# Kernel optimization log

Measured on AMD Instinct MI355X. Metric: run time of the kernel, lower is better.

## Reference

```python
"""Hybrid bidirectional encoder trunk: 4 interleaved post-norm DeepNorm layers.

Layer i uses token mixer (i mod 3): 0 -> chunked gMLP spatial gating (A),
1 -> grouped 2-D Fourier mixing (B), 2 -> multi-scale centred pooling (C).
Each token mixer is followed by a dense squared-ReLU MLP. Residual update per
sub-layer: x <- LayerNorm(alpha * x + f(x)), alpha = (2*DEPTH)^(1/4).

Inputs: x (BATCH, SEQ, D_MODEL) float32, plus per-layer parameters stacked
along a leading axis (per mixer type or per layer). Output: (BATCH, SEQ, D_MODEL).
"""
import jax, jax.numpy as jnp
from jax import lax

D_MODEL = 1024
BATCH = 16
SEQ = 4096
DEPTH = 4

N_MIXERS = 3
D_FF = 4 * D_MODEL
DEEPNORM_ALPHA = (2.0 * DEPTH) ** 0.25
DEEPNORM_BETA = (8.0 * DEPTH) ** -0.25
LN_EPS = 1e-5

A_CHUNK = 128
A_WIDTH = D_MODEL
A_GROUPS = 8
A_GROUP_DIM = A_WIDTH // A_GROUPS

B_GROUPS = 4
B_GROUP_DIM = D_MODEL // B_GROUPS

POOL_WINDOWS = (2, 4, 8, 16)
C_GROUPS = len(POOL_WINDOWS)
C_GROUP_DIM = D_MODEL // C_GROUPS

N_A = (DEPTH + 2) // 3
N_B = (DEPTH + 1) // 3
N_C = DEPTH // 3


def _layer_norm(x, g, b):
    xf = x.astype(jnp.float32)
    mu = jnp.mean(xf, axis=-1, keepdims=True)
    var = jnp.mean(jnp.square(xf - mu), axis=-1, keepdims=True)
    return ((xf - mu) * lax.rsqrt(var + LN_EPS) * g + b).astype(x.dtype)


def _centred_window_mean(z, w):
    """Mean over positions [t - w//2, t - w//2 + w) clipped to the sequence,
    divided by the number of valid positions. z: (B, S, C)."""
    b, s, c = z.shape
    zf = z.astype(jnp.float32)
    cs = jnp.concatenate([jnp.zeros((b, 1, c), jnp.float32), jnp.cumsum(zf, axis=1)], axis=1)
    t = jnp.arange(s)
    lo = jnp.clip(t - w // 2, 0, s)
    hi = jnp.clip(t - w // 2 + w, 0, s)
    window_sum = jnp.take(cs, hi, axis=1) - jnp.take(cs, lo, axis=1)
    count = (hi - lo).astype(jnp.float32)[None, :, None]
    return (window_sum / count).astype(z.dtype)


def spatial_gating_mixer(x, w_in, ln_g, ln_b, w_s, b_s, w_out):
    """gMLP spatial gating over chunks of A_CHUNK positions, one full (unmasked)
    A_CHUNK x A_CHUNK position-mixing matrix per channel group."""
    bsz, s, _ = x.shape
    z = jax.nn.gelu(x @ w_in)
    u, v = jnp.split(z, 2, axis=-1)
    v = _layer_norm(v, ln_g, ln_b)
    v = v.reshape(bsz, s // A_CHUNK, A_CHUNK, A_GROUPS, A_GROUP_DIM)
    mixed = jnp.einsum('gqp,bnpgd->bnqgd', w_s, v) + b_s.T[None, None, :, :, None]
    out = u * mixed.reshape(bsz, s, A_WIDTH)
    return out @ w_out


def fourier_mixer(x, w_in, ln_g, ln_b, w_out):
    """Per channel group: real part of the orthonormal 2-D DFT over
    (positions, group channels) of the group-normalised projected input."""
    bsz, s, _ = x.shape
    z = (x @ w_in).reshape(bsz, s, B_GROUPS, B_GROUP_DIM)
    z = _layer_norm(z, ln_g, ln_b)
    f = jnp.fft.fft2(z.astype(jnp.float32), axes=(1, 3), norm="ortho").real
    return f.astype(x.dtype).reshape(bsz, s, D_MODEL) @ w_out


def multiscale_pool_mixer(x, w_in, w_grp, scale, w_out):
    """Four channel groups: centred window mean (2/4/8/16) minus the token,
    per-group linear map, per-channel scale."""
    bsz, s, _ = x.shape
    z = (x @ w_in).reshape(bsz, s, C_GROUPS, C_GROUP_DIM)
    pooled = jnp.stack(
        [_centred_window_mean(z[:, :, g], w) - z[:, :, g] for g, w in enumerate(POOL_WINDOWS)],
        axis=2)
    mixed = jnp.einsum('bsgc,gcd->bsgd', pooled, w_grp).reshape(bsz, s, D_MODEL) * scale
    return mixed @ w_out


def squared_relu_mlp(x, w1, b1, w2, b2):
    h = jnp.square(jax.nn.relu(x @ w1 + b1))
    return h @ w2 + b2


def setup_inputs(seed: int = 0) -> dict:
    key = jax.random.key(seed)
    ks = iter(jax.random.split(key, 32))

    def normal(shape, scale):
        return jax.random.normal(next(ks), shape, jnp.float32) * scale

    def gain(shape):
        return 1.0 + normal(shape, 0.05)

    d, f = D_MODEL, D_FF
    return {
        "x": normal((BATCH, SEQ, d), 1.0),
        "ln1_g": gain((DEPTH, d)),
        "ln1_b": normal((DEPTH, d), 0.02),
        "ffn_w1": normal((DEPTH, d, f), d ** -0.5),
        "ffn_b1": normal((DEPTH, f), 0.02),
        "ffn_w2": normal((DEPTH, f, d), DEEPNORM_BETA * f ** -0.5),
        "ffn_b2": normal((DEPTH, d), 0.02),
        "ln2_g": gain((DEPTH, d)),
        "ln2_b": normal((DEPTH, d), 0.02),
        "a_w_in": normal((N_A, d, 2 * A_WIDTH), d ** -0.5),
        "a_ln_g": gain((N_A, A_WIDTH)),
        "a_ln_b": normal((N_A, A_WIDTH), 0.02),
        "a_w_s": normal((N_A, A_GROUPS, A_CHUNK, A_CHUNK), A_CHUNK ** -0.5),
        "a_b_s": gain((N_A, A_GROUPS, A_CHUNK)),
        "a_w_out": normal((N_A, A_WIDTH, d), DEEPNORM_BETA * A_WIDTH ** -0.5),
        "b_w_in": normal((N_B, d, d), d ** -0.5),
        "b_ln_g": gain((N_B, B_GROUPS, B_GROUP_DIM)),
        "b_ln_b": normal((N_B, B_GROUPS, B_GROUP_DIM), 0.02),
        "b_w_out": normal((N_B, d, d), DEEPNORM_BETA * d ** -0.5),
        "c_w_in": normal((N_C, d, d), d ** -0.5),
        "c_w_grp": normal((N_C, C_GROUPS, C_GROUP_DIM, C_GROUP_DIM), C_GROUP_DIM ** -0.5),
        "c_scale": gain((N_C, d)),
        "c_w_out": normal((N_C, d, d), DEEPNORM_BETA * d ** -0.5),
    }


def reference(x, ln1_g, ln1_b, ffn_w1, ffn_b1, ffn_w2, ffn_b2, ln2_g, ln2_b,
              a_w_in, a_ln_g, a_ln_b, a_w_s, a_b_s, a_w_out,
              b_w_in, b_ln_g, b_ln_b, b_w_out,
              c_w_in, c_w_grp, c_scale, c_w_out):
    for i in range(DEPTH):
        kind, j = i % N_MIXERS, i // N_MIXERS
        if kind == 0:
            y = spatial_gating_mixer(x, a_w_in[j], a_ln_g[j], a_ln_b[j], a_w_s[j], a_b_s[j], a_w_out[j])
        elif kind == 1:
            y = fourier_mixer(x, b_w_in[j], b_ln_g[j], b_ln_b[j], b_w_out[j])
        else:
            y = multiscale_pool_mixer(x, c_w_in[j], c_w_grp[j], c_scale[j], c_w_out[j])
        x = _layer_norm(DEEPNORM_ALPHA * x + y, ln1_g[i], ln1_b[i])
        y = squared_relu_mlp(x, ffn_w1[i], ffn_b1[i], ffn_w2[i], ffn_b2[i])
        x = _layer_norm(DEEPNORM_ALPHA * x + y, ln2_g[i], ln2_b[i])
    return x
```

## Files before the change

kernel.hip:

```cpp
#include <hip/hip_runtime.h>
#include <hip/hip_cooperative_groups.h>
#include <cstdio>
namespace cg = cooperative_groups;

#define LAS __attribute__((address_space(3)))
typedef unsigned short bf16_t;
typedef short bf16x8 __attribute__((ext_vector_type(8)));
typedef float f32x4 __attribute__((ext_vector_type(4)));
typedef float f32x2 __attribute__((ext_vector_type(2)));
typedef unsigned u32x4 __attribute__((ext_vector_type(4)));
typedef unsigned u32x2 __attribute__((ext_vector_type(2)));

constexpr int MT = 65536, DM = 1024, FF = 4096, SEQ = 4096;
constexpr float ALPHA = 1.681792830507429f;
constexpr float LN_EPS = 1e-5f;
constexpr int NTHREADS = 512;
constexpr int LDS_STAGE = 131072;
constexpr int LDS_SPF = LDS_STAGE + 8256 + 2048;
constexpr int LDS_VEC = LDS_SPF + 8192;
constexpr int LDS_BYTES = LDS_VEC + 3072;
#ifndef FFN_NCH
#define FFN_NCH 4
#endif
#ifndef PHMASK
// ... 130 lines not shown
            __builtin_amdgcn_fence(__ATOMIC_ACQUIRE, "agent");
            asm volatile("s_waitcnt vmcnt(0)" ::: "memory");
        }
    }
    __syncthreads();
}

__device__ __forceinline__ int lds_byte(int r, int c) { const int st = (r >> 4) * 2 + (c >> 5), rr = r & 15, cc = c & 31, ob = rr * 64 + cc * 2; return st * 1024 + (ob ^ (((ob >> 9) & 1) << 5)); }
__device__ __forceinline__ void stage_rc(int b, int& R, int& C) { const int st = b / 1024, sb = b % 1024, swz = sb ^ (((sb >> 9) & 1) << 5); R = (st >> 1) * 16 + swz / 64; C = (st & 1) * 32 + (swz % 64) / 2; }
__device__ __forceinline__ int perm32(int rho) { const int n = rho >> 4, i = rho & 15; return 8 * (i >> 2) + 4 * n + (i & 3); }

struct Unit { int pm, pn; };
__device__ __forceinline__ bool unit_next(int i, int nM, int nN, int G, int c, Unit& u) {
    const int nwg = nM * nN;
    const long L = (long)i * G + c; if (L >= nwg) return false;
    int wgid = (int)L; { const int q = nwg / NXCD, r = nwg % NXCD, xcd = wgid % NXCD, off = wgid / NXCD; wgid = (xcd < r ? xcd * (q + 1) : r * (q + 1) + (xcd - r) * q) + off; }
    const int nig = WGM * nN, gid = wgid / nig, fm = gid * WGM, gsz = (nM - fm) < WGM ? (nM - fm) : WGM;
    u.pm = fm + ((wgid % nig) % gsz); u.pn = (wgid % nig) / gsz; return true;
}
template <int GM> __device__ __forceinline__ void unit_off(const Unit& u, int lda, int ldb, size_t& ao, size_t& bo, size_t& bo1) {
    if (GM == 0) { ao = (size_t)u.pm * 256 * lda * 2; bo = (size_t)u.pn * 256 * ldb * 2; }
    if (GM == 1) { ao = (size_t)u.pm * 256 * lda * 2; const int b = u.pn >> 4, j = u.pn & 15;
        bo = ((size_t)(b * 4096 + 1 + 128 * j) * ldb + (size_t)(u.pm >> 1) * 256) * 2; bo1 = ((size_t)(b * 4096 + 3968 - 128 * j) * ldb + (size_t)(u.pm >> 1) * 256) * 2; }
    if (GM == 2) { ao = (size_t)(u.pm & 15) * 256 * lda * 2; bo = ((size_t)(u.pm >> 4) * 1024 + (size_t)u.pn * 128) * ldb * 2; bo1 = bo + 4096; }
    if (GM == 3) { ao = ((size_t)u.pm * 256 * lda + (size_t)u.pn * 256) * 2; bo = (size_t)u.pn * 256 * ldb * 2; }
    if (GM != 1 && GM != 2) bo1 = bo + (size_t)HALF * ldb * 2;
}

template <int GM, bool REV = false, class Epi>
__device__ __forceinline__ void gemm_phase(LAS unsigned char* lds, int wave_id, const bf16_t* Ab, const bf16_t* Bb, int lda, int ldb, int K, int nM, int nN, const Epi& E) {
    unsigned z_ = 0u; asm volatile("" : "+v"(z_));   int tid_ = wave_id * 64 + (int)__builtin_amdgcn_mbcnt_hi(~0u, __builtin_amdgcn_mbcnt_lo(~0u, z_));
    const int tid = tid_, wid = __builtin_amdgcn_readfirstlane(tid >> 6), lane = tid & 63, wr = wid >> 2, wc = wid & 3, fr = lane & 15, fq = lane >> 4;
    const int nt = K / BK; const int G = gridDim.x, cblk = blockIdx.x;
    constexpr bool MIR = (GM == 1);
    unsigned voffA, voffB, voffBm;
    { int R, C; stage_rc(tid * 16, R, C); const int Rb = (R & ~31) + perm32(R & 31);
        voffA = (unsigned)(R * lda + C) * 2u; voffB = (unsigned)(Rb * ldb + C) * 2u; voffBm = (unsigned)((127 - Rb) * ldb + C) * 2u; }
    const long r64A = (long)64 * lda * 2, r64B = (long)64 * ldb * 2;
    const size_t kstep = (size_t)(BK * 2);
    const size_t hstepA = (size_t)HALF * lda * 2, hstepB = (GM == 2) ? (size_t)4096 : (size_t)HALF * ldb * 2;
    constexpr bool SKIPX = (GM == 2);
    const unsigned ldsw = (unsigned)wid * 1024u;
    const int aoff = lds_byte(wr * 64 + fr, fq * 8), boff = lds_byte(wc * 32 + fr, fq * 8);
#define PG8_SA(b, h) (((b) * 2 + (h)) * HTB)
#define PG8_SB(b, h) ((4 + (b) * 2 + (h)) * HTB)
#define PG8_STAGE_(bufoff, gbase, voff, r64) do { _Pragma("unroll") for (int _i = 0; _i < 2; ++_i) { const char* g_ = (const char*)(gbase) + (long)_i * (r64); asm volatile("" : "+s"(g_));   \
        __builtin_amdgcn_global_load_lds((const unsigned*)(g_ + (voff)), (LAS unsigned*)(lds + (bufoff) + ldsw + _i * 8192), 16, 0, 0); } } while (0)
#define PG8_STAGE(bufoff, gbase, voff) PG8_STAGE_##voff(bufoff, gbase)
#define PG8_STAGE_voffA(bufoff, gbase) PG8_STAGE_(bufoff, gbase, voffA, r64A)
#define PG8_STAGE_voffB(bufoff, gbase) PG8_STAGE_(bufoff, gbase, voffB, r64B)
#define PG8_STAGEB1(bufoff, gbase) do { if (MIR) PG8_STAGE_(bufoff, gbase, voffBm, -r64B); else PG8_STAGE_(bufoff, gbase, voffB, r64B); } while (0)
#define PG8_LDA(dst, b, h) do { _Pragma("unroll") for (int m = 0; m < 4; ++m) _Pragma("unroll") for (int k = 0; k < 2; ++k) dst[m][k] = *(const LAS bf16x8*)(lds + PG8_SA(b, h) + aoff + m * 2048 + k * 1024); } while (0)
#define PG8_LDB(dst, b, h) do { _Pragma("unroll") for (int n = 0; n < 2; ++n) _Pragma("unroll") for (int k = 0; k < 2; ++k) dst[n][k] = *(const LAS bf16x8*)(lds + PG8_SB(b, h) + boff + n * 2048 + k * 1024); } while (0)
#define PG8_MMA(ai, bj, At, Bt) do { __builtin_amdgcn_s_setprio(1); _Pragma("unroll") for (int m = 0; m < 4; ++m) _Pragma("unroll") for (int n = 0; n < 2; ++n) _Pragma("unroll") for (int k = 0; k < 2; ++k) \
        acc[ai][bj][m][n] = __builtin_amdgcn_mfma_f32_16x16x32_bf16(Bt[n][k], At[m][k], acc[ai][bj][m][n], 0, 0, 0); __builtin_amdgcn_s_setprio(0); } while (0)
#define PG8_WAIT_V(n) asm volatile("s_waitcnt vmcnt(" #n ")" ::: "memory")
#define PG8_WAIT_L(n) asm volatile("s_waitcnt lgkmcnt(" #n ")" ::: "memory")
#define PG8_BAR __builtin_amdgcn_s_barrier()
#define PG8_SCHED __builtin_amdgcn_sched_barrier(0)
    Unit cur, nxt; int ui = 0;
#define PG8_RI(i) (REV ? ((nM * nN + G - 1) / G - 1 - (i)) : (i))
    (void)unit_next(PG8_RI(0), nM, nN, G, cblk, cur);
    f32x4 acc[2][2][4][2];
#pragma unroll
    for (int a = 0; a < 2; ++a)
#pragma unroll
        for (int b = 0; b < 2; ++b)
#pragma unroll
            for (int m = 0; m < 4; ++m)
#pragma unroll
                for (int n = 0; n < 2; ++n) acc[a][b][m][n] = (f32x4){0.f, 0.f, 0.f, 0.f};
    bf16x8 At[4][2], B0[2][2], B1[2][2];
    size_t ao, bo, bo1; unit_off<GM>(cur, lda, ldb, ao, bo, bo1);
    const char* cA = (const char*)Ab + ao; const char* cB = (const char*)Bb + bo; const char* cB1 = (const char*)Bb + bo1;
    PG8_STAGE(PG8_SB(0, 0), cB, voffB); PG8_STAGE(PG8_SA(0, 0), cA, voffA); PG8_STAGEB1(PG8_SB(0, 1), cB1); PG8_STAGE(PG8_SA(0, 1), cA + hstepA, voffA);
    if (wr == 1) PG8_BAR;
    PG8_WAIT_V(4); PG8_BAR;
    PG8_STAGE(PG8_SB(1, 0), cB + kstep, voffB); PG8_STAGE(PG8_SA(1, 0), cA + kstep, voffA); PG8_STAGEB1(PG8_SB(1, 1), cB1 + kstep);
    PG8_WAIT_V(6); PG8_BAR;
    for (;;) {
        const bool has_next = (!REV || ui + 1 < (nM * nN + G - 1) / G) && unit_next(PG8_RI(ui + 1), nM, nN, G, cblk, nxt);
        const char* nA = cA; const char* nB = cB; const char* nB1 = cB1;
        if (has_next) { unit_off<GM>(nxt, lda, ldb, ao, bo, bo1); nA = (const char*)Ab + ao; nB = (const char*)Bb + bo; nB1 = (const char*)Bb + bo1; }
#pragma unroll 1
        for (int t = 0; t < nt; t += 2) {
            const bool last = (t == nt - 2);
            if (Epi::SPF) { if (last) {
                const char* sp_ = (const char*)E.spf_src() + (size_t)cur.pm * 8192 + (size_t)wid * 1024; asm volatile("" : "+s"(sp_));
                const unsigned lo_ = (unsigned)__builtin_amdgcn_mbcnt_hi(~0u, __builtin_amdgcn_mbcnt_lo(~0u, 0u)) * 16u;
                __builtin_amdgcn_global_load_lds((const unsigned*)(sp_ + lo_), (LAS unsigned*)(lds + LDS_SPF + ldsw), 16, 0, 0); } }
            if (Epi::TPF) { if (last) {
                const int b_ = cur.pn >> 4, j_ = cur.pn & 15;
                const size_t t0_ = (wid < 4) ? (size_t)(b_ * 4096 + 1 + 128 * j_) : (size_t)(b_ * 4096 + 3968 - 128 * j_);
                const char* sp_ = (const char*)E.spf_src() + t0_ * 32 + (size_t)(wid & 3) * 1024; asm volatile("" : "+s"(sp_));
                const unsigned lo_ = (unsigned)__builtin_amdgcn_mbcnt_hi(~0u, __builtin_amdgcn_mbcnt_lo(~0u, 0u)) * 16u;
                __builtin_amdgcn_global_load_lds((const unsigned*)(sp_ + lo_), (LAS unsigned*)(lds + LDS_SPF + ldsw), 16, 0, 0); } }
            if (Epi::NVEC > 0) { if (last) {
                const unsigned lo4_ = (unsigned)__builtin_amdgcn_mbcnt_hi(~0u, __builtin_amdgcn_mbcnt_lo(~0u, 0u)) * 4u;
                const size_t vo_ = ((size_t)E.vec_off(cur.pm, cur.pn) + (size_t)(wid & 3) * 64) * 4;
#define PG8_VEC(k_) do { const char* vp_ = (const char*)E.vec_src(k_) + vo_; asm volatile("" : "+s"(vp_)); \
                    __builtin_amdgcn_global_load_lds((const unsigned*)(vp_ + lo4_), (LAS unsigned*)(lds + LDS_VEC + (k_) * 1024 + (wid & 3) * 256), 4, 0, 0); } while (0)
                if (wid < 4) { PG8_VEC(0); if (Epi::NVEC > 2) PG8_VEC(2); }
                else { if (Epi::NVEC > 1) PG8_VEC(1); }
#undef PG8_VEC
            } }
            const char* a1 = cA + (size_t)(t + 1) * kstep;
            const char* a2 = last ? nA : cA + (size_t)(t + 2) * kstep; const char* b2 = last ? nB : cB + (size_t)(t + 2) * kstep;
            const char* a3 = a2 + kstep; const char* b3 = b2 + kstep;
            const char* b2h = MIR ? (last ? nB1 : cB1 + (size_t)(t + 2) * kstep) : b2 + hstepB; const char* b3h = b2h + kstep;
            PG8_LDB(B0, 0, 0); PG8_SCHED; PG8_LDA(At, 0, 0); PG8_STAGE(PG8_SA(1, 1), a1 + hstepA, voffA);
            PG8_WAIT_L(8); PG8_BAR; PG8_WAIT_L(0); PG8_MMA(0, 0, At, B0); PG8_BAR; PG8_SCHED;
            PG8_LDB(B1, 0, 1); PG8_STAGE(PG8_SB(0, 0), b2, voffB);
            PG8_BAR; PG8_WAIT_L(0); if (!SKIPX) PG8_MMA(0, 1, At, B1); PG8_BAR;
            PG8_LDA(At, 0, 1); PG8_STAGE(PG8_SA(0, 0), a2, voffA);
            PG8_BAR; PG8_WAIT_L(0); if (!SKIPX) PG8_MMA(1, 0, At, B0); PG8_BAR; PG8_SCHED;
            PG8_STAGEB1(PG8_SB(0, 1), b2h);
            PG8_WAIT_V(6); PG8_BAR; PG8_MMA(1, 1, At, B1); PG8_BAR;
            PG8_LDB(B0, 1, 0); PG8_SCHED; PG8_LDA(At, 1, 0); PG8_STAGE(PG8_SA(0, 1), a2 + hstepA, voffA);
            PG8_WAIT_L(8); PG8_BAR; PG8_WAIT_L(0); PG8_MMA(0, 0, At, B0); PG8_BAR; PG8_SCHED;
            PG8_LDB(B1, 1, 1); PG8_STAGE(PG8_SB(1, 0), b3, voffB);
            PG8_BAR; PG8_WAIT_L(0); if (!SKIPX) PG8_MMA(0, 1, At, B1); PG8_BAR;
            PG8_LDA(At, 1, 1); PG8_STAGE(PG8_SA(1, 0), a3, voffA);
            PG8_BAR; PG8_WAIT_L(0); if (!SKIPX) PG8_MMA(1, 0, At, B0); PG8_BAR; PG8_SCHED;
            PG8_STAGEB1(PG8_SB(1, 1), b3h);
            PG8_WAIT_V(6); PG8_BAR; PG8_MMA(1, 1, At, B1); PG8_BAR;
        }
        if constexpr (!Epi::AFTER_DRAIN) { int pm_ = cur.pm, pn_ = cur.pn, ln_ = lane;
          asm volatile("" : "+s"(pm_), "+s"(pn_), "+v"(ln_));
          E(acc, pm_, pn_, wr, wc, ln_ & 15, ln_ >> 4, lds + LDS_STAGE); }
        if (!has_next) break;
#pragma unroll
        for (int a = 0; a < 2; ++a)
#pragma unroll
            for (int b = 0; b < 2; ++b)
#pragma unroll
                for (int m = 0; m < 4; ++m)
#pragma unroll
                    for (int n = 0; n < 2; ++n) acc[a][b][m][n] = (f32x4){0.f, 0.f, 0.f, 0.f};
        cur = nxt; cA = nA; cB = nB; cB1 = nB1; ++ui;
    }
    PG8_WAIT_V(0);
    if (wr == 0) PG8_BAR;
    PG8_BAR;
    if constexpr (Epi::AFTER_DRAIN) { int pm_ = cur.pm, pn_ = cur.pn, ln_ = lane;
        asm volatile("" : "+s"(pm_), "+s"(pn_), "+v"(ln_));
        E(acc, pm_, pn_, wid, wr, wc, ln_ & 15, ln_ >> 4, lds + LDS_STAGE); }
#undef PG8_SA
#undef PG8_SB
#undef PG8_STAGE
#undef PG8_STAGE_
#undef PG8_STAGE_voffA
#undef PG8_STAGE_voffB
#undef PG8_STAGEB1
#undef PG8_LDA
#undef PG8_LDB
#undef PG8_MMA
#undef PG8_WAIT_V
#undef PG8_WAIT_L
#undef PG8_BAR
#undef PG8_SCHED
#undef PG8_RI
}


template <int ACT, int STATS, bool FOLD> struct EpiAct {
    static constexpr bool TPF = false, AFTER_DRAIN = false, SPF = FOLD; static constexpr int NVEC = FOLD ? 2 : 0;
    __device__ __forceinline__ const float* spf_src() const { return ST; }
    __device__ __forceinline__ const float* vec_src(int k) const { return k ? cb : c1; }
    __device__ __forceinline__ int vec_off(int pm, int pn) const { return pn * 256; }
    bf16_t* O; int ldc; const float* ST; const float* c1; const float* cb; float* STO;
    __device__ __forceinline__ void operator()(const f32x4 (&acc)[2][2][4][2], int pm, int pn, int wr, int wc, int fr, int fq, LAS unsigned char* xl) const {
        const int urow0 = pm * BM + wr * 64, ucol0 = pn * BM + wc * 32;
        const unsigned lst = (unsigned)(fr * ldc + fq * 8) * 2u;
        constexpr bool fold = FOLD;
        f32x4 vc1[2][2], vcb[2][2];
#pragma unroll
        for (int bj = 0; bj < 2; ++bj)
#pragma unroll
            for (int n = 0; n < 2; ++n) {
                const int vo = (wc * 32 + bj * HALF + n * 4 + fq * 8) * 4;
                vc1[bj][n] = fold ? *(const LAS f32x4*)(xl + (LDS_VEC - LDS_STAGE) + vo) : (f32x4){0.f, 0.f, 0.f, 0.f};
                vcb[bj][n] = fold ? *(const LAS f32x4*)(xl + (LDS_VEC - LDS_STAGE) + 1024 + vo) : (f32x4){0.f, 0.f, 0.f, 0.f}; }
        const bool dostats = (STATS == 1) || (STATS == 2 && pn >= 4);
        const int slot = (STATS == 2 ? (pn - 4) : pn);
#pragma unroll
        for (int ai = 0; ai < 2; ++ai)
#pragma unroll
            for (int m = 0; m < 4; ++m) {
                const int urow = urow0 + ai * HALF + m * 16;
// ... 10 lines not shown
                        for (int j = 0; j < 4; ++j) { v0[j] = gelu_tanh(v0[j]); v1[j] = gelu_tanh(v1[j]); } }
                    if (ACT == 2) {
#pragma unroll
                        for (int j = 0; j < 4; ++j) { v0[j] = fmaxf(v0[j], 0.f); v1[j] = fmaxf(v1[j], 0.f); }
                        v0 = v0 * v0; v1 = v1 * v1; }
                    if (STATS != 0) {
                        s += ((v0[0] + v0[1]) + (v0[2] + v0[3])) + ((v1[0] + v1[1]) + (v1[2] + v1[3]));
                        q += ((v0[0] * v0[0] + v0[1] * v0[1]) + (v0[2] * v0[2] + v0[3] * v0[3])) + ((v1[0] * v1[0] + v1[1] * v1[1]) + (v1[2] * v1[2] + v1[3] * v1[3])); }
                    u32x4 w; w.x = pk2(v0[0], v0[1]); w.y = pk2(v0[2], v0[3]); w.z = pk2(v1[0], v1[1]); w.w = pk2(v1[2], v1[3]);
                    *UP(u32x4, O, ((size_t)urow * ldc + ucol0 + bj * HALF) * 2, lst) = w;
                }
                if (STATS != 0) {
                    if (dostats) {
                        const int ln = fq * 16 + fr; s += shx(s, ln, 16); s += shx(s, ln, 32); q += shx(q, ln, 16); q += shx(q, ln, 32);
                        if (fq == 0) *(LAS f32x2*)(xl + (ai * HALF + wr * 64 + m * 16 + fr) * 32 + wc * 8) = (f32x2){s, q};
                    } }
                asm volatile("" ::: "memory");
            }
        if (STATS != 0) { if (dostats) stats_publish(xl, STO, pm, slot, wr, wc, fr, fq); }
    }
};

template <bool RAW, bool BIAS, bool F32> struct EpiRes {
    static constexpr bool TPF = false, AFTER_DRAIN = false, SPF = !RAW; static constexpr int NVEC = RAW ? 0 : (BIAS ? 3 : 2);
    __device__ __forceinline__ const float* spf_src() const { return STp; }
    __device__ __forceinline__ const float* vec_src(int k) const { return k == 0 ? g : (k == 1 ? b : bias); }
    __device__ __forceinline__ int vec_off(int pm, int pn) const { return pn * 256; }
    const float* xraw; const bf16_t* tprev; const float* STp; const float* g; const float* b; const float* bias;
    bf16_t* O; float* Of; float* STO;
    __device__ __forceinline__ void operator()(const f32x4 (&acc)[2][2][4][2], int pm, int pn, int wr, int wc, int fr, int fq, LAS unsigned char* xl) const {
        const int urow0 = pm * BM + wr * 64, ucol0 = pn * BM + wc * 32;
        const unsigned l16 = (unsigned)(fr * DM + fq * 8) * 2u, l32 = (unsigned)(fr * DM + fq * 8) * 4u;
        constexpr bool raw = RAW;
        f32x4 vg[2][2], vb[2][2];
#pragma unroll
        for (int bj = 0; bj < 2; ++bj)
#pragma unroll
            for (int n = 0; n < 2; ++n) {
                const int vo = (wc * 32 + bj * HALF + n * 4 + fq * 8) * 4;
                vg[bj][n] = raw ? (f32x4){1.f, 1.f, 1.f, 1.f} : *(const LAS f32x4*)(xl + (LDS_VEC - LDS_STAGE) + vo);
                vb[bj][n] = raw ? (f32x4){0.f, 0.f, 0.f, 0.f} : ALPHA * *(const LAS f32x4*)(xl + (LDS_VEC - LDS_STAGE) + 1024 + vo);
                if (BIAS) vb[bj][n] += *(const LAS f32x4*)(xl + (LDS_VEC - LDS_STAGE) + 2048 + vo); }
        constexpr int LA = RAW ? 1 : 2;
        u32x4 tq[8][2]; f32x4 xq[8][2][2];
#define RES_ISSUE(r_) do { const int ai_ = (r_) >> 2, m_ = (r_) & 3; _Pragma("unroll") for (int bj = 0; bj < 2; ++bj) { \
            const size_t uo_ = (size_t)(urow0 + ai_ * HALF + m_ * 16) * DM + ucol0 + bj * HALF; \
            if (raw) { xq[r_][bj][0] = *UP(const f32x4, xraw, uo_ * 4, l32); xq[r_][bj][1] = *UP(const f32x4, xraw, uo_ * 4 + 16, l32); } \
// ... 12 lines not shown
                    const size_t uoff = (size_t)(urow0 + ai * HALF + m * 16) * DM + ucol0 + bj * HALF;
                    f32x4 r0, r1;
                    if (raw) { r0 = xq[r][bj][0]; r1 = xq[r][bj][1]; }
                    else { const u32x4 w = tq[r][bj];
                        r0 = (f32x4){bf_lo(w.x), bf_hi(w.x), bf_lo(w.y), bf_hi(w.y)}; r1 = (f32x4){bf_lo(w.z), bf_hi(w.z), bf_lo(w.w), bf_hi(w.w)}; }
                    const float ars = ALPHA * rstd;
                    const f32x4 v0 = (r0 - mu) * ars * vg[bj][0] + (acc[ai][bj][m][0] + vb[bj][0]);
                    const f32x4 v1 = (r1 - mu) * ars * vg[bj][1] + (acc[ai][bj][m][1] + vb[bj][1]);
                    s += ((v0[0] + v0[1]) + (v0[2] + v0[3])) + ((v1[0] + v1[1]) + (v1[2] + v1[3]));
                    q += ((v0[0] * v0[0] + v0[1] * v0[1]) + (v0[2] * v0[2] + v0[3] * v0[3])) + ((v1[0] * v1[0] + v1[1] * v1[1]) + (v1[2] * v1[2] + v1[3] * v1[3]));
                    if (F32) { *UP(f32x4, Of, uoff * 4, l32) = v0; *UP(f32x4, Of, uoff * 4 + 16, l32) = v1; }
                    else { u32x4 w; w.x = pk2(v0[0], v0[1]); w.y = pk2(v0[2], v0[3]); w.z = pk2(v1[0], v1[1]); w.w = pk2(v1[2], v1[3]); *UP(u32x4, O, uoff * 2, l16) = w; }
                }
                const int ln = fq * 16 + fr; s += shx(s, ln, 16); s += shx(s, ln, 32); q += shx(q, ln, 16); q += shx(q, ln, 32);
                if (fq == 0) *(LAS f32x2*)(xl + (ai * HALF + wr * 64 + m * 16 + fr) * 32 + wc * 8) = (f32x2){s, q};
                asm volatile("" ::: "memory");
            }
#undef RES_ISSUE
        stats_publish(xl, STO, pm, pn, wr, wc, fr, fq);
    }
};

struct EpiFinal {
    static constexpr bool TPF = false, AFTER_DRAIN = true, SPF = true; static constexpr int NVEC = 3;
    __device__ __forceinline__ const float* spf_src() const { return STp; }
    __device__ __forceinline__ const float* vec_src(int k) const { return k == 0 ? g : (k == 1 ? b : bias); }
    __device__ __forceinline__ int vec_off(int pm, int pn) const { return pn * 256; }
    const bf16_t* tprev; const float* STp; const float* g; const float* b; const float* bias; const float* g2; const float* b2;
    float* Of; unsigned long long* xbuf; unsigned* cnt;
    __device__ __forceinline__ void operator()(f32x4 (&acc)[2][2][4][2], int pm, int pn, int wid, int wr, int wc, int fr, int fq, LAS unsigned char* xl) const {
        const int urow0 = pm * BM + wr * 64, ucol0 = pn * BM + wc * 32;
        const unsigned l16 = (unsigned)(fr * DM + fq * 8) * 2u, l32 = (unsigned)(fr * DM + fq * 8) * 4u;
        const int ln = fq * 16 + fr;
        LAS f32x2* S = (LAS f32x2*)(xl + 8256);
        {
            f32x4 vg[2][2], vb[2][2];
#pragma unroll
            for (int bj = 0; bj < 2; ++bj)
#pragma unroll
                for (int n = 0; n < 2; ++n) { const int vo = (wc * 32 + bj * HALF + n * 4 + fq * 8) * 4;
                    vg[bj][n] = *(const LAS f32x4*)(xl + (LDS_VEC - LDS_STAGE) + vo);
                    vb[bj][n] = ALPHA * *(const LAS f32x4*)(xl + (LDS_VEC - LDS_STAGE) + 1024 + vo) + *(const LAS f32x4*)(xl + (LDS_VEC - LDS_STAGE) + 2048 + vo); }
#pragma unroll
            for (int ai = 0; ai < 2; ++ai)
#pragma unroll
                for (int m = 0; m < 4; ++m) {
                    float mu, rstd_; row_stats4_lds(xl + (LDS_SPF - LDS_STAGE), ai * HALF + wr * 64 + m * 16 + fr, mu, rstd_);
                    const float ars = ALPHA * rstd_;
                    float s = 0.f, q = 0.f;
#pragma unroll
                    for (int bj = 0; bj < 2; ++bj) {
                        const size_t uoff = (size_t)(urow0 + ai * HALF + m * 16) * DM + ucol0 + bj * HALF;
                        const u32x4 w = *UP(const u32x4, tprev, uoff * 2, l16);
                        const f32x4 r0 = (f32x4){bf_lo(w.x), bf_hi(w.x), bf_lo(w.y), bf_hi(w.y)}, r1 = (f32x4){bf_lo(w.z), bf_hi(w.z), bf_lo(w.w), bf_hi(w.w)};
                        const f32x4 v0 = (r0 - mu) * ars * vg[bj][0] + (acc[ai][bj][m][0] + vb[bj][0]);
                        const f32x4 v1 = (r1 - mu) * ars * vg[bj][1] + (acc[ai][bj][m][1] + vb[bj][1]);
                        s += ((v0[0] + v0[1]) + (v0[2] + v0[3])) + ((v1[0] + v1[1]) + (v1[2] + v1[3]));
                        q += ((v0[0] * v0[0] + v0[1] * v0[1]) + (v0[2] * v0[2] + v0[3] * v0[3])) + ((v1[0] * v1[0] + v1[1] * v1[1]) + (v1[2] * v1[2] + v1[3] * v1[3]));
                        acc[ai][bj][m][0] = v0; acc[ai][bj][m][1] = v1;
                    }
                    s += shx(s, ln, 16); s += shx(s, ln, 32); q += shx(q, ln, 16); q += shx(q, ln, 32);
                    if (fq == 0) *(LAS f32x2*)(xl + (ai * HALF + wr * 64 + m * 16 + fr) * 32 + wc * 8) = (f32x2){s, q};
                    if (m & 1) asm volatile("" ::: "memory");
                }
        }
        asm volatile("s_waitcnt lgkmcnt(0)" ::: "memory"); __builtin_amdgcn_s_barrier(); asm volatile("" ::: "memory");
        const int rl = wid * 32 + (ln & 31);
        if (ln < 32) {
            const f32x4 a = *(const LAS f32x4*)(xl + rl * 32), c = *(const LAS f32x4*)(xl + rl * 32 + 16);
            const float s = (a.x + a.z) + (c.x + c.z), q = (a.y + a.w) + (c.y + c.w);
            __hip_atomic_store(xbuf + ((size_t)(pm * BM + rl) * 4 + pn), ((unsigned long long)__float_as_uint(q) << 32) | __float_as_uint(s), __ATOMIC_RELAXED, __HIP_MEMORY_SCOPE_AGENT);
// ... 16 lines not shown
        }
        asm volatile("s_waitcnt lgkmcnt(0)" ::: "memory"); __builtin_amdgcn_s_barrier(); asm volatile("" ::: "memory");
        f32x4 wg2[2][2], wb2[2][2];
#pragma unroll
        for (int bj = 0; bj < 2; ++bj)
#pragma unroll
            for (int n = 0; n < 2; ++n) { const int uc = (ucol0 + bj * HALF + n * 4) * 4; wg2[bj][n] = *UP(const f32x4, g2, uc, fq * 32); wb2[bj][n] = *UP(const f32x4, b2, uc, fq * 32); }
#pragma unroll
        for (int ai = 0; ai < 2; ++ai)
#pragma unroll
            for (int m = 0; m < 4; ++m) {
                const f32x2 sr = S[ai * HALF + wr * 64 + m * 16 + fr];
#pragma unroll
                for (int bj = 0; bj < 2; ++bj) {
                    const size_t uoff = (size_t)(urow0 + ai * HALF + m * 16) * DM + ucol0 + bj * HALF;
                    *UP(f32x4, Of, uoff * 4, l32) = (acc[ai][bj][m][0] - sr.x) * sr.y * wg2[bj][0] + wb2[bj][0];
                    *UP(f32x4, Of, uoff * 4 + 16, l32) = (acc[ai][bj][m][1] - sr.x) * sr.y * wg2[bj][1] + wb2[bj][1];
                }
            }
    }
};

struct EpiChanDft {
    static constexpr bool AFTER_DRAIN = false, SPF = false, TPF = true; static constexpr int NVEC = 2;
    __device__ __forceinline__ const float* spf_src() const { return STV; }
    __device__ __forceinline__ const float* vec_src(int k) const { return k ? c2 : c1; }
    __device__ __forceinline__ int vec_off(int pm, int pn) const { return pm * 256; }
    const float* STV; const float* c1; const float* c2; bf16_t* PT;
    __device__ __forceinline__ void operator()(f32x4 (&acc)[2][2][4][2], int pm, int pn, int wr, int wc, int fr, int fq, LAS unsigned char* xl) const {
        const int g = pm >> 1, part = pm & 1;
        const int bidx = pn >> 4, j = pn & 15;
        const int r0 = wc * 32 + fq * 8;
        const float sgn = part ? -1.0f : 1.0f;
        float kk[8];
#pragma unroll
        for (int bj = 0; bj < 2; ++bj) {
            float rs[8];
#pragma unroll
            for (int e = 0; e < 8; ++e) {
                const f32x2 a = *(const LAS f32x2*)(xl + (LDS_SPF - LDS_STAGE) + (bj ? (4096 + (127 - r0 - e) * 32) : ((r0 + e) * 32)) + g * 8);
                const float m_ = a.x * (1.0f / 256.0f); const float var = fmaxf(a.y * (1.0f / 256.0f) - m_ * m_, 0.f);
                rs[e] = __builtin_amdgcn_rsqf(var + LN_EPS);
                kk[e] = bj ? kk[e] + sgn * m_ * rs[e] : m_ * rs[e]; }
#pragma unroll
            for (int ai = 0; ai < 2; ++ai)
#pragma unroll
                for (int m = 0; m < 4; ++m)
#pragma unroll
                    for (int e = 0; e < 4; ++e) { acc[ai][bj][m][0][e] *= rs[e]; acc[ai][bj][m][1][e] *= rs[4 + e]; }
            asm volatile("" ::: "memory");
        }
#pragma unroll
        for (int ai = 0; ai < 2; ++ai)
#pragma unroll
            for (int m = 0; m < 4; ++m) {
                const int l = ai * HALF + wr * 64 + m * 16 + fr;
                const float cc1 = *(const LAS float*)(xl + (LDS_VEC - LDS_STAGE) + l * 4), cc2 = (1.0f + sgn) * *(const LAS float*)(xl + (LDS_VEC - LDS_STAGE) + 1024 + l * 4);
                bf16_t* rowp = PT + ((size_t)(bidx * 1024 + g * 256 + l) * 4096 + part * 2048 + 128 * j + r0);
                f32x4 v0 = acc[ai][0][m][0] + sgn * acc[ai][1][m][0] + cc2, v1 = acc[ai][0][m][1] + sgn * acc[ai][1][m][1] + cc2;
#pragma unroll
                for (int e = 0; e < 4; ++e) { v0[e] -= cc1 * kk[e]; v1[e] -= cc1 * kk[4 + e]; }
                u32x4 w; w.x = pk2(v0[0], v0[1]); w.y = pk2(v0[2], v0[3]); w.z = pk2(v1[0], v1[1]); w.w = pk2(v1[2], v1[3]);
                *(u32x4*)rowp = w;
                asm volatile("" ::: "memory");
            }
    }
};

struct EpiDftSym {
    static constexpr bool TPF = false, AFTER_DRAIN = false, SPF = false; static constexpr int NVEC = 0;
    __device__ __forceinline__ const float* spf_src() const { return nullptr; }
    __device__ __forceinline__ const float* vec_src(int) const { return nullptr; }
    __device__ __forceinline__ int vec_off(int, int) const { return 0; }
    bf16_t* O; const float* side;
    __device__ __forceinline__ void operator()(const f32x4 (&acc)[2][2][4][2], int pm, int pn, int wr, int wc, int fr, int fq, LAS unsigned char* xl) const {
        const int b = pm >> 4, kt = pm & 15;
        const int ucol0 = pn * HALF + wc * 32;
        f32x4 vsd[2];
#pragma unroll
        for (int n = 0; n < 2; ++n) vsd[n] = *UP(const f32x4, side, (b * 1024 + ucol0 + n * 4) * 4, fq * 32) * (1.0f / 1024.0f);
#pragma unroll
        for (int m = 0; m < 4; ++m) {
            const int k = 1 + 128 * kt + wr * 64 + m * 16 + fr;
            const f32x4 c0 = acc[0][0][m][0] + vsd[0], c1 = acc[0][0][m][1] + vsd[1], s0 = acc[1][1][m][0], s1 = acc[1][1][m][1];
            const f32x4 p0 = c0 + s0, p1 = c1 + s1, q0 = c0 - s0, q1 = c1 - s1;
            u32x4 w; w.x = pk2(p0[0], p0[1]); w.y = pk2(p0[2], p0[3]); w.z = pk2(p1[0], p1[1]); w.w = pk2(p1[2], p1[3]);
            *(u32x4*)(O + ((size_t)b * 4096 + k) * DM + ucol0 + fq * 8) = w;
            u32x4 z; z.x = pk2(q0[0], q0[1]); z.y = pk2(q0[2], q0[3]); z.z = pk2(q1[0], q1[1]); z.w = pk2(q1[2], q1[3]);
            *(u32x4*)(O + ((size_t)b * 4096 + (4096 - k)) * DM + ucol0 + fq * 8) = z;
            asm volatile("" ::: "memory");
        }
    }
};

struct EpiPlain {
    static constexpr bool TPF = false, AFTER_DRAIN = false, SPF = false; static constexpr int NVEC = 0;
    __device__ __forceinline__ const float* spf_src() const { return nullptr; }
    __device__ __forceinline__ const float* vec_src(int) const { return nullptr; }
    __device__ __forceinline__ int vec_off(int, int) const { return 0; }
    bf16_t* O; const float* scale; const float* side;
    __device__ __forceinline__ void operator()(const f32x4 (&acc)[2][2][4][2], int pm, int pn, int wr, int wc, int fr, int fq, LAS unsigned char* xl) const {
        const int urow0 = pm * BM + wr * 64, ucol0 = pn * BM + wc * 32;
        const unsigned l16 = (unsigned)(fr * DM + fq * 8) * 2u;
        f32x4 vs[2][2], vsd[2][2];
#pragma unroll
        for (int bj = 0; bj < 2; ++bj)
#pragma unroll
            for (int n = 0; n < 2; ++n) { vs[bj][n] = scale ? *UP(const f32x4, scale, (ucol0 + bj * HALF + n * 4) * 4, fq * 32) : (f32x4){1.f, 1.f, 1.f, 1.f};
                vsd[bj][n] = side ? *UP(const f32x4, side, ((pm >> 4) * 1024 + ucol0 + bj * HALF + n * 4) * 4, fq * 32) * (1.0f / 1024.0f) : (f32x4){0.f, 0.f, 0.f, 0.f}; }
#pragma unroll
        for (int ai = 0; ai < 2; ++ai)
#pragma unroll
            for (int m = 0; m < 4; ++m) {
#pragma unroll
                for (int bj = 0; bj < 2; ++bj) {
                    const f32x4 v0 = acc[ai][bj][m][0] * vs[bj][0] + vsd[bj][0], v1 = acc[ai][bj][m][1] * vs[bj][1] + vsd[bj][1];
                    u32x4 w; w.x = pk2(v0[0], v0[1]); w.y = pk2(v0[2], v0[3]); w.z = pk2(v1[0], v1[1]); w.w = pk2(v1[2], v1[3]);
                    *UP(u32x4, O, ((size_t)(urow0 + ai * HALF + m * 16) * DM + ucol0 + bj * HALF) * 2, l16) = w;
                }
// ... 265 lines not shown
                            for (int e = 0; e < 4; ++e) { const int idx = (l * (lane * 4 + e)) & 255; acc_ += zn[e] * cospif((float)idx * (1.0f / 128.0f)); }
                            acc_ = wave_sum(acc_, lane); if (lane == 0) SIDE0[o0 + t] = acc_; }
                    }
                }
                EpiChanDft E{STV, C1CD, C2CD, PT};
                if (PHMASK & (1u << 3)) gemm_phase<1>(lds, wave_id, WCD, ZB, 256, DM, 256, 8, MT / 256, E);
            }
            GSYNC();
            {
                {
                    FRESH_IDS();
                    for (int o = gw; o < 16384; o += NGW) {
                        const bf16_t* pr = PT + (size_t)o * 4096 + lane * 32;
                        float acc_ = 0.f;
#pragma unroll
                        for (int c4 = 0; c4 < 4; ++c4) { const u32x4 w = *(const u32x4*)(pr + c4 * 8);
                            float last = bf_hi(w.w); if (c4 == 3 && lane == 63) last *= 0.5f;
                            acc_ += ((bf_lo(w.x) + bf_hi(w.x)) + (bf_lo(w.y) + bf_hi(w.y))) + ((bf_lo(w.z) + bf_hi(w.z)) + (bf_lo(w.w) + last)); }
                        acc_ = wave_sum(acc_, lane);
                        if (lane == 0) FB[((size_t)(o >> 10) * 4096) * DM + (o & 1023)] = (bf16_t)(pk2((acc_ + SIDE0[o]) * (1.0f / 1024.0f), 0.f) & 0xffffu);
                    }
                }
                EpiDftSym E{FB, SIDE0};
                if (PHMASK & (1u << 4)) gemm_phase<2>(lds, wave_id, DSEQ, PT, 2048, 4096, 2048, 256, 8, E);
            }
            GSYNC();
            {
                EpiRes<false, false, false> E{nullptr, T2, ST2p, g2p, b2p, nullptr, T1, nullptr, ST1};
                if (PHMASK & (1u << 5)) gemm_phase<0>(lds, wave_id, FB, BWOUT, DM, DM, DM, MT / 256, DM / 256, E);
            }
        } else {
            bf16_t* ZC = H; bf16_t* PC = H + (size_t)MT * DM; bf16_t* MC = H + (size_t)2 * MT * DM;
            {
                EpiAct<0, 0, true> E{ZC, DM, ST2p, C1MIX + layer * 2048, CBMIX + layer * 2048, nullptr};
                if (PHMASK & (1u << 6)) gemm_phase<0>(lds, wave_id, T2, CWIN, DM, DM, DM, MT / 256, DM / 256, E);
            }
            GSYNC();
            if (PHMASK & (1u << 22)) {
                FRESH_IDS();
                for (size_t task = gt; task < (size_t)(MT / 32) * 128; task += NGT) {
                    const int co = (int)(task & 127); const size_t seg = task >> 7;
                    const int gidx = co >> 5, w = 2 << gidx, half = w >> 1;
                    const size_t t0 = seg * 32; const int s0 = (int)(t0 & 4095); const size_t bbase = t0 - s0;
                    const bf16_t* zc = ZC + co * 8;
                    float sum[8];
#pragma unroll
                    for (int e = 0; e < 8; ++e) sum[e] = 0.f;
// ... 77 lines not shown
```

Baseline: 7.078 ms.

## Exploit channel-DFT conjugate symmetry to halve sequence-DFT GEMM tiles

The sequence-DFT GEMM (GM==2) now covers 256 channel columns per tile and half the column tiles (nN 8→4). The epilogue writes each result both directly and mirrored across the channel group (store_mirror), relying on real-DFT symmetry, and handles the Nyquist column with a single extra narrow MFMA. The TPF LDS prefetch of token stats is removed; EpiChanDft and EpiFinal now read stats and vectors straight from global memory. This cuts MFMA work in that phase, at the cost of scattered, unaligned mirrored stores and uncached global loads in the epilogues.

```diff
diff --git a/kernel.hip b/kernel.hip
--- a/kernel.hip
+++ b/kernel.hip
@@ -176,7 +176,7 @@
     if (GM == 0) { ao = (size_t)u.pm * 256 * lda * 2; bo = (size_t)u.pn * 256 * ldb * 2; }
     if (GM == 1) { ao = (size_t)u.pm * 256 * lda * 2; const int b = u.pn >> 4, j = u.pn & 15;
         bo = ((size_t)(b * 4096 + 1 + 128 * j) * ldb + (size_t)(u.pm >> 1) * 256) * 2; bo1 = ((size_t)(b * 4096 + 3968 - 128 * j) * ldb + (size_t)(u.pm >> 1) * 256) * 2; }
-    if (GM == 2) { ao = (size_t)(u.pm & 15) * 256 * lda * 2; bo = ((size_t)(u.pm >> 4) * 1024 + (size_t)u.pn * 128) * ldb * 2; bo1 = bo + 4096; }
+    if (GM == 2) { ao = (size_t)(u.pm & 15) * 256 * lda * 2; bo = ((size_t)(u.pm >> 4) * 1024 + (size_t)u.pn * 256) * ldb * 2; bo1 = bo + 4096; }
     if (GM == 3) { ao = ((size_t)u.pm * 256 * lda + (size_t)u.pn * 256) * 2; bo = (size_t)u.pn * 256 * ldb * 2; }
     if (GM != 1 && GM != 2) bo1 = bo + (size_t)HALF * ldb * 2;
 }
@@ -189,7 +189,7 @@
     constexpr bool MIR = (GM == 1);
     unsigned voffA, voffB, voffBm;
     { int R, C; stage_rc(tid * 16, R, C); const int Rb = (R & ~31) + perm32(R & 31);
-        voffA = (unsigned)(R * lda + C) * 2u; voffB = (unsigned)(Rb * ldb + C) * 2u; voffBm = (unsigned)((127 - Rb) * ldb + C) * 2u; }
+        voffA = (unsigned)(R * lda + C) * 2u; voffB = (unsigned)(Rb * ldb + C) * 2u; voffBm = MIR ? (unsigned)((127 - Rb) * ldb + C) * 2u : voffB + ((GM == 2 && Rb == 0) ? (unsigned)(128 * ldb * 2 - 4096) : 0u); }
     const long r64A = (long)64 * lda * 2, r64B = (long)64 * ldb * 2;
     const size_t kstep = (size_t)(BK * 2);
     const size_t hstepA = (size_t)HALF * lda * 2, hstepB = (GM == 2) ? (size_t)4096 : (size_t)HALF * ldb * 2;
@@ -203,7 +203,10 @@
 #define PG8_STAGE(bufoff, gbase, voff) PG8_STAGE_##voff(bufoff, gbase)
 #define PG8_STAGE_voffA(bufoff, gbase) PG8_STAGE_(bufoff, gbase, voffA, r64A)
 #define PG8_STAGE_voffB(bufoff, gbase) PG8_STAGE_(bufoff, gbase, voffB, r64B)
-#define PG8_STAGEB1(bufoff, gbase) do { if (MIR) PG8_STAGE_(bufoff, gbase, voffBm, -r64B); else PG8_STAGE_(bufoff, gbase, voffB, r64B); } while (0)
+#define PG8_STAGE1_(bufoff, gbase, voff, i_) do { const char* g_ = (const char*)(gbase) + (long)(i_) * r64B; asm volatile("" : "+s"(g_)); \
+        __builtin_amdgcn_global_load_lds((const unsigned*)(g_ + (voff)), (LAS unsigned*)(lds + (bufoff) + ldsw + (i_) * 8192), 16, 0, 0); } while (0)
+#define PG8_STAGEB1(bufoff, gbase) do { if (MIR) PG8_STAGE_(bufoff, gbase, voffBm, -r64B); else if (GM == 2) { PG8_STAGE1_(bufoff, gbase, voffBm, 0); PG8_STAGE1_(bufoff, gbase, voffB, 1); } \
+        else PG8_STAGE_(bufoff, gbase, voffB, r64B); } while (0)
 #define PG8_LDA(dst, b, h) do { _Pragma("unroll") for (int m = 0; m < 4; ++m) _Pragma("unroll") for (int k = 0; k < 2; ++k) dst[m][k] = *(const LAS bf16x8*)(lds + PG8_SA(b, h) + aoff + m * 2048 + k * 1024); } while (0)
 #define PG8_LDB(dst, b, h) do { _Pragma("unroll") for (int n = 0; n < 2; ++n) _Pragma("unroll") for (int k = 0; k < 2; ++k) dst[n][k] = *(const LAS bf16x8*)(lds + PG8_SB(b, h) + boff + n * 2048 + k * 1024); } while (0)
 #define PG8_MMA(ai, bj, At, Bt) do { __builtin_amdgcn_s_setprio(1); _Pragma("unroll") for (int m = 0; m < 4; ++m) _Pragma("unroll") for (int n = 0; n < 2; ++n) _Pragma("unroll") for (int k = 0; k < 2; ++k) \
@@ -243,12 +246,6 @@
                 const char* sp_ = (const char*)E.spf_src() + (size_t)cur.pm * 8192 + (size_t)wid * 1024; asm volatile("" : "+s"(sp_));
                 const unsigned lo_ = (unsigned)__builtin_amdgcn_mbcnt_hi(~0u, __builtin_amdgcn_mbcnt_lo(~0u, 0u)) * 16u;
                 __builtin_amdgcn_global_load_lds((const unsigned*)(sp_ + lo_), (LAS unsigned*)(lds + LDS_SPF + ldsw), 16, 0, 0); } }
-            if (Epi::TPF) { if (last) {
-                const int b_ = cur.pn >> 4, j_ = cur.pn & 15;
-                const size_t t0_ = (wid < 4) ? (size_t)(b_ * 4096 + 1 + 128 * j_) : (size_t)(b_ * 4096 + 3968 - 128 * j_);
-                const char* sp_ = (const char*)E.spf_src() + t0_ * 32 + (size_t)(wid & 3) * 1024; asm volatile("" : "+s"(sp_));
-                const unsigned lo_ = (unsigned)__builtin_amdgcn_mbcnt_hi(~0u, __builtin_amdgcn_mbcnt_lo(~0u, 0u)) * 16u;
-                __builtin_amdgcn_global_load_lds((const unsigned*)(sp_ + lo_), (LAS unsigned*)(lds + LDS_SPF + ldsw), 16, 0, 0); } }
             if (Epi::NVEC > 0) { if (last) {
                 const unsigned lo4_ = (unsigned)__builtin_amdgcn_mbcnt_hi(~0u, __builtin_amdgcn_mbcnt_lo(~0u, 0u)) * 4u;
                 const size_t vo_ = ((size_t)E.vec_off(cur.pm, cur.pn) + (size_t)(wid & 3) * 64) * 4;
@@ -265,7 +262,10 @@
             PG8_LDB(B0, 0, 0); PG8_SCHED; PG8_LDA(At, 0, 0); PG8_STAGE(PG8_SA(1, 1), a1 + hstepA, voffA);
             PG8_WAIT_L(8); PG8_BAR; PG8_WAIT_L(0); PG8_MMA(0, 0, At, B0); PG8_BAR; PG8_SCHED;
             PG8_LDB(B1, 0, 1); PG8_STAGE(PG8_SB(0, 0), b2, voffB);
-            PG8_BAR; PG8_WAIT_L(0); if (!SKIPX) PG8_MMA(0, 1, At, B1); PG8_BAR;
+            PG8_BAR; PG8_WAIT_L(0); if (!SKIPX) PG8_MMA(0, 1, At, B1);
+            if (SKIPX) { if (wc == 0) { __builtin_amdgcn_s_setprio(1); _Pragma("unroll") for (int m = 0; m < 4; ++m) _Pragma("unroll") for (int k = 0; k < 2; ++k)
+                acc[0][1][m][0] = __builtin_amdgcn_mfma_f32_16x16x32_bf16(B1[0][k], At[m][k], acc[0][1][m][0], 0, 0, 0); __builtin_amdgcn_s_setprio(0); } }
+            PG8_BAR;
             PG8_LDA(At, 0, 1); PG8_STAGE(PG8_SA(0, 0), a2, voffA);
             PG8_BAR; PG8_WAIT_L(0); if (!SKIPX) PG8_MMA(1, 0, At, B0); PG8_BAR; PG8_SCHED;
             PG8_STAGEB1(PG8_SB(0, 1), b2h);
@@ -273,7 +273,10 @@
             PG8_LDB(B0, 1, 0); PG8_SCHED; PG8_LDA(At, 1, 0); PG8_STAGE(PG8_SA(0, 1), a2 + hstepA, voffA);
             PG8_WAIT_L(8); PG8_BAR; PG8_WAIT_L(0); PG8_MMA(0, 0, At, B0); PG8_BAR; PG8_SCHED;
             PG8_LDB(B1, 1, 1); PG8_STAGE(PG8_SB(1, 0), b3, voffB);
-            PG8_BAR; PG8_WAIT_L(0); if (!SKIPX) PG8_MMA(0, 1, At, B1); PG8_BAR;
+            PG8_BAR; PG8_WAIT_L(0); if (!SKIPX) PG8_MMA(0, 1, At, B1);
+            if (SKIPX) { if (wc == 0) { __builtin_amdgcn_s_setprio(1); _Pragma("unroll") for (int m = 0; m < 4; ++m) _Pragma("unroll") for (int k = 0; k < 2; ++k)
+                acc[0][1][m][0] = __builtin_amdgcn_mfma_f32_16x16x32_bf16(B1[0][k], At[m][k], acc[0][1][m][0], 0, 0, 0); __builtin_amdgcn_s_setprio(0); } }
+            PG8_BAR;
             PG8_LDA(At, 1, 1); PG8_STAGE(PG8_SA(1, 0), a3, voffA);
             PG8_BAR; PG8_WAIT_L(0); if (!SKIPX) PG8_MMA(1, 0, At, B0); PG8_BAR; PG8_SCHED;
             PG8_STAGEB1(PG8_SB(1, 1), b3h);
@@ -306,6 +309,7 @@
 #undef PG8_STAGE_voffA
 #undef PG8_STAGE_voffB
 #undef PG8_STAGEB1
+#undef PG8_STAGE1_
 #undef PG8_LDA
 #undef PG8_LDB
 #undef PG8_MMA
@@ -318,7 +322,7 @@
 
 
 template <int ACT, int STATS, bool FOLD> struct EpiAct {
-    static constexpr bool TPF = false, AFTER_DRAIN = false, SPF = FOLD; static constexpr int NVEC = FOLD ? 2 : 0;
+    static constexpr bool AFTER_DRAIN = false, SPF = FOLD; static constexpr int NVEC = FOLD ? 2 : 0;
     __device__ __forceinline__ const float* spf_src() const { return ST; }
     __device__ __forceinline__ const float* vec_src(int k) const { return k ? cb : c1; }
     __device__ __forceinline__ int vec_off(int pm, int pn) const { return pn * 256; }
@@ -375,7 +379,7 @@
 };
 
 template <bool RAW, bool BIAS, bool F32> struct EpiRes {
-    static constexpr bool TPF = false, AFTER_DRAIN = false, SPF = !RAW; static constexpr int NVEC = RAW ? 0 : (BIAS ? 3 : 2);
+    static constexpr bool AFTER_DRAIN = false, SPF = !RAW; static constexpr int NVEC = RAW ? 0 : (BIAS ? 3 : 2);
     __device__ __forceinline__ const float* spf_src() const { return STp; }
     __device__ __forceinline__ const float* vec_src(int k) const { return k == 0 ? g : (k == 1 ? b : bias); }
     __device__ __forceinline__ int vec_off(int pm, int pn) const { return pn * 256; }
@@ -434,10 +438,10 @@
 };
 
 struct EpiFinal {
-    static constexpr bool TPF = false, AFTER_DRAIN = true, SPF = true; static constexpr int NVEC = 3;
-    __device__ __forceinline__ const float* spf_src() const { return STp; }
-    __device__ __forceinline__ const float* vec_src(int k) const { return k == 0 ? g : (k == 1 ? b : bias); }
-    __device__ __forceinline__ int vec_off(int pm, int pn) const { return pn * 256; }
+    static constexpr bool AFTER_DRAIN = true, SPF = false; static constexpr int NVEC = 0;
+    __device__ __forceinline__ const float* spf_src() const { return nullptr; }
+    __device__ __forceinline__ const float* vec_src(int) const { return nullptr; }
+    __device__ __forceinline__ int vec_off(int, int) const { return 0; }
     const bf16_t* tprev; const float* STp; const float* g; const float* b; const float* bias; const float* g2; const float* b2;
     float* Of; unsigned long long* xbuf; unsigned* cnt;
     __device__ __forceinline__ void operator()(f32x4 (&acc)[2][2][4][2], int pm, int pn, int wid, int wr, int wc, int fr, int fq, LAS unsigned char* xl) const {
@@ -450,15 +454,18 @@
 #pragma unroll
             for (int bj = 0; bj < 2; ++bj)
 #pragma unroll
-                for (int n = 0; n < 2; ++n) { const int vo = (wc * 32 + bj * HALF + n * 4 + fq * 8) * 4;
-                    vg[bj][n] = *(const LAS f32x4*)(xl + (LDS_VEC - LDS_STAGE) + vo);
-                    vb[bj][n] = ALPHA * *(const LAS f32x4*)(xl + (LDS_VEC - LDS_STAGE) + 1024 + vo) + *(const LAS f32x4*)(xl + (LDS_VEC - LDS_STAGE) + 2048 + vo); }
+                for (int n = 0; n < 2; ++n) { const int uc = (ucol0 + bj * HALF + n * 4) * 4;
+                    vg[bj][n] = *UP(const f32x4, g, uc, fq * 32); vb[bj][n] = ALPHA * *UP(const f32x4, b, uc, fq * 32) + *UP(const f32x4, bias, uc, fq * 32); }
+            float mu8[2][4], rs8[2][4];
 #pragma unroll
             for (int ai = 0; ai < 2; ++ai)
 #pragma unroll
+                for (int m = 0; m < 4; ++m) row_stats4(STp, urow0 + ai * HALF + m * 16, fr, fq, mu8[ai][m], rs8[ai][m]);
+#pragma unroll
+            for (int ai = 0; ai < 2; ++ai)
+#pragma unroll
                 for (int m = 0; m < 4; ++m) {
-                    float mu, rstd_; row_stats4_lds(xl + (LDS_SPF - LDS_STAGE), ai * HALF + wr * 64 + m * 16 + fr, mu, rstd_);
-                    const float ars = ALPHA * rstd_;
+                    const float mu = mu8[ai][m], ars = ALPHA * rs8[ai][m];
                     float s = 0.f, q = 0.f;
 #pragma unroll
                     for (int bj = 0; bj < 2; ++bj) {
@@ -521,8 +528,8 @@
 };
 
 struct EpiChanDft {
-    static constexpr bool AFTER_DRAIN = false, SPF = false, TPF = true; static constexpr int NVEC = 2;
-    __device__ __forceinline__ const float* spf_src() const { return STV; }
+    static constexpr bool AFTER_DRAIN = false, SPF = false; static constexpr int NVEC = 2;
+    __device__ __forceinline__ const float* spf_src() const { return nullptr; }
     __device__ __forceinline__ const float* vec_src(int k) const { return k ? c2 : c1; }
     __device__ __forceinline__ int vec_off(int pm, int pn) const { return pm * 256; }
     const float* STV; const float* c1; const float* c2; bf16_t* PT;
@@ -537,7 +544,8 @@
             float rs[8];
 #pragma unroll
             for (int e = 0; e < 8; ++e) {
-                const f32x2 a = *(const LAS f32x2*)(xl + (LDS_SPF - LDS_STAGE) + (bj ? (4096 + (127 - r0 - e) * 32) : ((r0 + e) * 32)) + g * 8);
+                const int tok = bidx * 4096 + (bj ? (4095 - 128 * j - r0 - e) : (1 + 128 * j + r0 + e));
+                const f32x2 a = *(const f32x2*)(STV + (size_t)tok * 8 + g * 2);
                 const float m_ = a.x * (1.0f / 256.0f); const float var = fmaxf(a.y * (1.0f / 256.0f) - m_ * m_, 0.f);
                 rs[e] = __builtin_amdgcn_rsqf(var + LN_EPS);
                 kk[e] = bj ? kk[e] + sgn * m_ * rs[e] : m_ * rs[e]; }
@@ -567,33 +575,49 @@
 };
 
 struct EpiDftSym {
-    static constexpr bool TPF = false, AFTER_DRAIN = false, SPF = false; static constexpr int NVEC = 0;
+    static constexpr bool AFTER_DRAIN = false, SPF = false; static constexpr int NVEC = 0;
     __device__ __forceinline__ const float* spf_src() const { return nullptr; }
     __device__ __forceinline__ const float* vec_src(int) const { return nullptr; }
     __device__ __forceinline__ int vec_off(int, int) const { return 0; }
     bf16_t* O; const float* side;
+    static __device__ __forceinline__ void store_mirror(bf16_t* rowp, int bc, bool has0, const f32x4& v0, const f32x4& v1) {
+        *(bf16_t*)(rowp + bc + 1) = (bf16_t)(pk2(v1[3], 0.f) & 0xffffu);
+        *(unsigned*)(rowp + bc + 2) = pk2(v1[2], v1[1]);
+        u32x2 w; w.x = pk2(v1[0], v0[3]); w.y = pk2(v0[2], v0[1]);
+        *(u32x2*)(rowp + bc + 4) = w;
+        if (has0) *(bf16_t*)(rowp + bc + 8) = (bf16_t)(pk2(v0[0], 0.f) & 0xffffu);
+    }
     __device__ __forceinline__ void operator()(const f32x4 (&acc)[2][2][4][2], int pm, int pn, int wr, int wc, int fr, int fq, LAS unsigned char* xl) const {
-        const int b = pm >> 4, kt = pm & 15;
-        const int ucol0 = pn * HALF + wc * 32;
+        const int b = pm >> 4, kt = pm & 15, g = pn;
+        const int l0 = wc * 32 + fq * 8;
+        const int ucol0 = g * 256 + wc * 32;
         f32x4 vsd[2];
 #pragma unroll
         for (int n = 0; n < 2; ++n) vsd[n] = *UP(const f32x4, side, (b * 1024 + ucol0 + n * 4) * 4, fq * 32) * (1.0f / 1024.0f);
+        const float sd128 = side[b * 1024 + g * 256 + 128] * (1.0f / 1024.0f);
+        const int bc = g * 256 + 248 - l0;
 #pragma unroll
         for (int m = 0; m < 4; ++m) {
             const int k = 1 + 128 * kt + wr * 64 + m * 16 + fr;
-            const f32x4 c0 = acc[0][0][m][0] + vsd[0], c1 = acc[0][0][m][1] + vsd[1], s0 = acc[1][1][m][0], s1 = acc[1][1][m][1];
+            bf16_t* r1 = O + ((size_t)b * 4096 + k) * DM; bf16_t* r2 = O + ((size_t)b * 4096 + (4096 - k)) * DM;
+            const f32x4 c0 = acc[0][0][m][0] + vsd[0], c1 = acc[0][0][m][1] + vsd[1], s1 = acc[1][1][m][1]; f32x4 s0 = acc[1][1][m][0];
+            if (l0 == 0) s0[0] = 0.f;
             const f32x4 p0 = c0 + s0, p1 = c1 + s1, q0 = c0 - s0, q1 = c1 - s1;
             u32x4 w; w.x = pk2(p0[0], p0[1]); w.y = pk2(p0[2], p0[3]); w.z = pk2(p1[0], p1[1]); w.w = pk2(p1[2], p1[3]);
-            *(u32x4*)(O + ((size_t)b * 4096 + k) * DM + ucol0 + fq * 8) = w;
+            *(u32x4*)(r1 + ucol0 + fq * 8) = w;
             u32x4 z; z.x = pk2(q0[0], q0[1]); z.y = pk2(q0[2], q0[3]); z.z = pk2(q1[0], q1[1]); z.w = pk2(q1[2], q1[3]);
-            *(u32x4*)(O + ((size_t)b * 4096 + (4096 - k)) * DM + ucol0 + fq * 8) = z;
+            *(u32x4*)(r2 + ucol0 + fq * 8) = z;
+            store_mirror(r1, bc, l0 != 0, q0, q1);
+            store_mirror(r2, bc, l0 != 0, p0, p1);
+            if (wc == 0 && fq == 0) { const bf16_t v = (bf16_t)(pk2(acc[0][1][m][0][0] + sd128, 0.f) & 0xffffu);
+                r1[g * 256 + 128] = v; r2[g * 256 + 128] = v; }
             asm volatile("" ::: "memory");
         }
     }
 };
 
 struct EpiPlain {
-    static constexpr bool TPF = false, AFTER_DRAIN = false, SPF = false; static constexpr int NVEC = 0;
+    static constexpr bool AFTER_DRAIN = false, SPF = false; static constexpr int NVEC = 0;
     __device__ __forceinline__ const float* spf_src() const { return nullptr; }
     __device__ __forceinline__ const float* vec_src(int) const { return nullptr; }
     __device__ __forceinline__ int vec_off(int, int) const { return 0; }
@@ -905,7 +929,7 @@
                     }
                 }
                 EpiDftSym E{FB, SIDE0};
-                if (PHMASK & (1u << 4)) gemm_phase<2>(lds, wave_id, DSEQ, PT, 2048, 4096, 2048, 256, 8, E);
+                if (PHMASK & (1u << 4)) gemm_phase<2>(lds, wave_id, DSEQ, PT, 2048, 4096, 2048, 256, 4, E);
             }
             GSYNC();
             {
```

After: 6.861 ms, median of 2. 1.03x faster.
